# Kernel tuning notes

Hardware: AMD Instinct MI355X
Metric: run time of the kernel (lower is better)

Reference implementation:

```python
import jax, jax.numpy as jnp
from jax import lax

D_MODEL = 1024
BATCH = 2
SEQ = 8192
DEPTH = 2
DEC_BATCH = 32
DEC_SEQ = 4
PAST_LEN = 8192
PAGE_SIZE = 128

N_A_LAYERS = DEPTH // 2
N_B_LAYERS = DEPTH - N_A_LAYERS
GDN_HEADS = 8
GDN_DK = 128
GDN_DV = 128
GDN_QK_DIM = GDN_HEADS * GDN_DK
GDN_V_DIM = GDN_HEADS * GDN_DV
GDN_CONV_DIM = 2 * GDN_QK_DIM + GDN_V_DIM
GDN_PROJ = GDN_CONV_DIM + GDN_V_DIM + 2 * GDN_HEADS
CONV_W = 4
GDN_CHUNK = 64
NSA_HEADS = 16
NSA_KV_HEADS = 4
NSA_HPG = NSA_HEADS // NSA_KV_HEADS
NSA_DH = D_MODEL // NSA_HEADS
CMP_BLOCK = 32
CMP_STRIDE = 16
CMP_HIDDEN = NSA_DH
SEL_BLOCK = 64
N_SEL = 16
WINDOW = 512
Q_BLOCK = 128
NSA_QG = NSA_HEADS * NSA_DH + 3 * NSA_HEADS
NSA_KV_PROJ = 6 * NSA_KV_HEADS * NSA_DH
PEER_HEADS = 8
PEER_DQ = 256
PEER_HALF = PEER_DQ // 2
N_KEYS = 128
N_EXPERTS = N_KEYS * N_KEYS
PEER_TOPK = 16
PEER_TOKEN_BLOCK = 128
EPS = 1e-6
NEG = -1e30
BIG = 1e30


def rmsnorm(x, gain):
    xf = x.astype(jnp.float32)
    y = xf * lax.rsqrt(jnp.mean(xf * xf, axis=-1, keepdims=True) + EPS)
    return (y * gain.astype(jnp.float32)).astype(x.dtype)


def l2norm(x):
    xf = x.astype(jnp.float32)
    return xf * lax.rsqrt(jnp.sum(xf * xf, axis=-1, keepdims=True) + EPS)


def masked_softmax(s, mask):
    s = jnp.where(mask, s, NEG)
    m = jnp.max(s, axis=-1, keepdims=True)
    p = jnp.exp(s - m) * mask
    return p / jnp.maximum(jnp.sum(p, axis=-1, keepdims=True), 1e-30)


def alibi_slopes():
    h = jnp.arange(1, NSA_HEADS + 1, dtype=jnp.float32)
    return jnp.exp2(-8.0 * h / NSA_HEADS).reshape(NSA_KV_HEADS, NSA_HPG)


def short_conv(u, buf0, w):
    L = u.shape[1]
    buf = jnp.concatenate([buf0.astype(u.dtype), u], axis=1)
    y = sum(buf[:, i:i + L] * w[i] for i in range(CONV_W))
    return jax.nn.silu(y), buf[:, L:]


def gated_delta_rule(q, k, v, g, beta, s0):
    Bsz, L, H, DK = q.shape
    C = GDN_CHUNK if L % GDN_CHUNK == 0 else L
    n = L // C

    def chunks(t):
        t = t.reshape((Bsz, n, C, H) + t.shape[3:])
        return jnp.moveaxis(t, (1, 3), (0, 2))

    qc, kc, vc, gc, bc = chunks(q), chunks(k), chunks(v), chunks(g), chunks(beta)
    gcum = jnp.cumsum(gc, axis=-1)
    idx = jnp.arange(C)
    lower = idx[:, None] >= idx[None, :]
    strict = idx[:, None] > idx[None, :]
    diff = gcum[..., :, None] - gcum[..., None, :]
    decay = jnp.where(lower, jnp.exp(jnp.where(lower, diff, 0.0)), 0.0)
    kb = kc * bc[..., None]
    a_mat = jnp.where(strict, jnp.einsum('nbhik,nbhjk->nbhij', kb, kc) * decay, 0.0)
    eye = jnp.eye(C, dtype=jnp.float32)
    t_mat = lax.linalg.triangular_solve(eye + a_mat, jnp.broadcast_to(eye, a_mat.shape),
                                        left_side=True, lower=True, unit_diagonal=True)
    u = t_mat @ (vc * bc[..., None])
    w = t_mat @ (kb * jnp.exp(gcum)[..., None])
    qk = jnp.where(lower, jnp.einsum('nbhik,nbhjk->nbhij', qc, kc) * decay, 0.0)

    def step(S, xs):
        q_i, k_i, u_i, w_i, g_i, qk_i = xs
        v_new = u_i - w_i @ S
        o = (q_i * jnp.exp(g_i)[..., None]) @ S + qk_i @ v_new
        g_last = g_i[..., -1]
        k_dec = k_i * jnp.exp(g_last[..., None] - g_i)[..., None]
        S = S * jnp.exp(g_last)[..., None, None] + jnp.einsum('bhck,bhcv->bhkv', k_dec, v_new)
        return S, o

    S, o = lax.scan(step, s0, (qc, kc, u, w, gcum, qk))
    o = jnp.moveaxis(o, (0, 2), (1, 3)).reshape(Bsz, L, H, v.shape[-1])
    return o, S


def gdn_mixer(h, s0, conv0, w_in, conv_w, a_log, dt_bias, o_gain, w_out):
    B, L, _ = h.shape
    proj = h @ w_in
    qkv, conv_state = short_conv(proj[..., :GDN_CONV_DIM], conv0, conv_w)
    z = proj[..., GDN_CONV_DIM:GDN_CONV_DIM + GDN_V_DIM].reshape(B, L, GDN_HEADS, GDN_DV)
    a = proj[..., GDN_CONV_DIM + GDN_V_DIM:GDN_CONV_DIM + GDN_V_DIM + GDN_HEADS].astype(jnp.float32)
    b = proj[..., GDN_CONV_DIM + GDN_V_DIM + GDN_HEADS:].astype(jnp.float32)
    q = l2norm(qkv[..., :GDN_QK_DIM].reshape(B, L, GDN_HEADS, GDN_DK)) * (GDN_DK ** -0.5)
    k = l2norm(qkv[..., GDN_QK_DIM:2 * GDN_QK_DIM].reshape(B, L, GDN_HEADS, GDN_DK))
    v = qkv[..., 2 * GDN_QK_DIM:].reshape(B, L, GDN_HEADS, GDN_DV).astype(jnp.float32)
    g = -jnp.exp(a_log.astype(jnp.float32)) * jax.nn.softplus(a + dt_bias.astype(jnp.float32))
    beta = jax.nn.sigmoid(b)
    o, s_new = gated_delta_rule(q, k, v, g, beta, s0.astype(jnp.float32))
    o = rmsnorm(o, o_gain) * jax.nn.silu(z.astype(jnp.float32))
    return o.reshape(B, L, GDN_V_DIM).astype(h.dtype) @ w_out, s_new, conv_state


def peer(h, w_q, sub_keys, u, v):
    shape = h.shape
    flat = h.reshape(-1, D_MODEL)
    n = flat.shape[0]
    blk = PEER_TOKEN_BLOCK
    nb = -(-n // blk)
    flat = jnp.pad(flat, ((0, nb * blk - n), (0, 0))).reshape(nb, blk, D_MODEL)

    def block(hb):
        q = (hb @ w_q).reshape(blk, PEER_HEADS, 2, PEER_HALF)
        s = jnp.einsum('thpd,hpkd->thpk', q, sub_keys, preferred_element_type=jnp.float32)
        s1, i1 = lax.top_k(s[:, :, 0], PEER_TOPK)
        s2, i2 = lax.top_k(s[:, :, 1], PEER_TOPK)
        cand = (s1[..., :, None] + s2[..., None, :]).reshape(blk, PEER_HEADS, PEER_TOPK * PEER_TOPK)
        cidx = (i1[..., :, None] * N_KEYS + i2[..., None, :]).reshape(blk, PEER_HEADS, PEER_TOPK * PEER_TOPK)
        top_s, pos = lax.top_k(cand, PEER_TOPK)
        eidx = jnp.take_along_axis(cidx, pos, axis=-1)
        gate = jax.nn.softmax(top_s, axis=-1)
        ue = u[eidx]
        ve = v[eidx]
        act = jax.nn.gelu(jnp.einsum('td,thkd->thk', hb, ue, preferred_element_type=jnp.float32))
        return jnp.einsum('thk,thkd->td', (gate * act).astype(ve.dtype), ve,
                          preferred_element_type=jnp.float32)

    out = lax.map(block, flat).reshape(nb * blk, D_MODEL)[:n]
    return out.reshape(shape).astype(h.dtype)


def shared_kv_rows(x, kv_ln, kv_w, k_gain):
    B, L, _ = x.shape
    kv = (rmsnorm(x, kv_ln) @ kv_w).reshape(B, L, 6, NSA_KV_HEADS, NSA_DH)
    k_sel = rmsnorm(kv[:, :, 2], k_gain[1])
    k_win = rmsnorm(kv[:, :, 4], k_gain[2])
    rows = jnp.stack([kv[:, :, 0], kv[:, :, 1], k_sel, kv[:, :, 3]], axis=2)
    win = jnp.stack([k_win, kv[:, :, 5]], axis=2)
    return rows, win


def compress(seq, w1, pe, w2):
    B, T, G, Dh = seq.shape
    n_chunk = T // CMP_STRIDE
    c = seq[:, :n_chunk * CMP_STRIDE].reshape(B, n_chunk, CMP_STRIDE, G, Dh)
    first = jnp.einsum('bcrgd,rdh->bcgh', c, w1[:CMP_STRIDE])
    second = jnp.einsum('bcrgd,rdh->bcgh', c, w1[CMP_STRIDE:])
    pe_term = jnp.einsum('rd,rdh->h', pe, w1)
    hid = jax.nn.gelu(first[:, :-1] + second[:, 1:] + pe_term)
    return jnp.einsum('bcgh,hd->bcgd', hid, w2)


def nsa_context(rows, win_all, win_pos0, q_block, band_len, k_gain, phi_w1, phi_pe, phi_w2):
    B, T = rows.shape[:2]
    k_cmp = rmsnorm(compress(rows[:, :, 0], phi_w1[0], phi_pe[0], phi_w2[0]), k_gain[0])
    v_cmp = compress(rows[:, :, 1], phi_w1[1], phi_pe[1], phi_w2[1])
    n_cmp = k_cmp.shape[1]
    cmp_start = jnp.arange(n_cmp, dtype=jnp.int32) * CMP_STRIDE
    cmp_end = cmp_start + CMP_BLOCK - 1
    n_sel = -(-T // SEL_BLOCK)
    sel = jnp.pad(rows[:, :, 2:], ((0, 0), (0, n_sel * SEL_BLOCK - T), (0, 0), (0, 0), (0, 0)))
    sel = sel.reshape(B, n_sel, SEL_BLOCK, 2, NSA_KV_HEADS, NSA_DH).transpose(3, 0, 4, 1, 2, 5)
    sel_start = jnp.arange(n_sel, dtype=jnp.int32) * SEL_BLOCK
    overlap = ((cmp_start[:, None] < sel_start[None, :] + SEL_BLOCK)
               & (cmp_end[:, None] >= sel_start[None, :])).astype(jnp.float32)
    return (k_cmp, v_cmp, cmp_end, sel[0], sel[1], overlap,
            win_all[:, :, 0], win_all[:, :, 1], win_pos0, q_block, band_len)


def nsa_mixer(h, pos0, ctx, w_qg, q_gain, w_out):
    k_cmp, v_cmp, cmp_end, k_sel, v_sel, overlap, k_win, v_win, win_pos0, q_block, band_len = ctx
    B, L, _ = h.shape
    G, HPG, DH = NSA_KV_HEADS, NSA_HPG, NSA_DH
    nb = L // q_block
    proj = h @ w_qg
    q = rmsnorm(proj[..., :NSA_HEADS * DH].reshape(B, L, G, HPG, DH), q_gain)
    gates = jax.nn.sigmoid(proj[..., NSA_HEADS * DH:].astype(jnp.float32)).reshape(B, L, 3, G, HPG)
    q_b = q.reshape(B, nb, q_block, G, HPG, DH).swapaxes(0, 1)
    g_b = gates.reshape(B, nb, q_block, 3, G, HPG).swapaxes(0, 1)
    t_b = (pos0 + jnp.arange(L, dtype=jnp.int32)).reshape(nb, q_block)
    starts = jnp.arange(nb, dtype=jnp.int32) * q_block
    slopes = alibi_slopes()[None, None, :, :, None]
    n_sel = k_sel.shape[2]
    k_top = min(N_SEL, n_sel)
    blk_ids = jnp.arange(n_sel, dtype=jnp.int32)
    bi = jnp.arange(B)[:, None, None, None]
    gi = jnp.arange(G)[None, None, :, None]
    scale = NSA_DH ** -0.5

    def block(args):
        qq, gg, tt, st = args
        dist_c = (tt[:, None] - cmp_end[None, :]).astype(jnp.float32)
        s_c = jnp.einsum('bqgnd,bcgd->bqgnc', qq, k_cmp, preferred_element_type=jnp.float32) * scale
        s_c = s_c - slopes * dist_c[None, :, None, None, :]
        p_c = masked_softmax(s_c, (dist_c >= 0)[None, :, None, None, :])
        o_c = jnp.einsum('bqgnc,bcgd->bqgnd', p_c.astype(v_cmp.dtype), v_cmp,
                         preferred_element_type=jnp.float32)
        imp = jnp.einsum('bqgnc,cj->bqgj', p_c, overlap)
        cur = tt // SEL_BLOCK
        forced = ((blk_ids[None] == 0) | (blk_ids[None] == cur[:, None])
# ... rest of the reference not shown
```

## Files before the change

### kernel.hip

```cpp
#include <hip/hip_runtime.h>
#include <cstdio>
#include <cstdint>

constexpr int DM = 1024, PB = 2, PT = 8192, SB = 32, SL = 4, PAST = 8192, PAGE = 128;
constexpr int MP = PB * PT;
constexpr int MS = SB * SL;
constexpr int MTOK = MP + MS;
constexpr int GH = 8, GDK = 128, GDV = 128, GCONV = 3072, GPROJ = 4112, CHUNK = 64, NCH = PT / CHUNK;
constexpr int NH = 16, NG = 4, HPG = 4, DH = 64, NQG = 1072, NKV = 1536, NKVQ = 2816, NKVQ_REAL = 2608;
constexpr int WINDOW = 512, NSELP = 128, NSELS = 129, NCMP = 511;
constexpr int PEH = 8, PEDQ = 256, PEHALF = 128, NKEYS = 128, NEXP = 16384, PETOP = 16;
constexpr int NPAGES = PAST / PAGE;
constexpr float EPS = 1e-6f;

constexpr size_t O_YP = 0;
constexpr size_t O_YS = O_YP + (size_t)MP * DM;
constexpr size_t O_KVP = O_YS + (size_t)MS * DM;
constexpr size_t O_WINP = O_KVP + (size_t)MP * 1024;
constexpr size_t O_GDNP = O_WINP + (size_t)PB * 512 * 512;
constexpr size_t O_CONVP = O_GDNP + (size_t)PB * GH * 128 * 128;
constexpr size_t O_KVS = O_CONVP + (size_t)PB * 3 * GCONV;
constexpr size_t O_WINS = O_KVS + (size_t)MS * 1024;
constexpr size_t O_GDNS = O_WINS + (size_t)SB * 512 * 512;
constexpr size_t O_CONVS = O_GDNS + (size_t)SB * GH * 128 * 128;
// ... 18 lines not shown
constexpr size_t WS_PROJ = al(WS_XNB + (size_t)MTOK * DM * 2);
constexpr size_t WS_GW = al(WS_PROJ + (size_t)MTOK * 4096 * 2);
constexpr size_t WS_GQ = WS_GW + (size_t)2048 * 64 * 128 * 2;
constexpr size_t WS_GKT = WS_GQ + (size_t)2048 * 64 * 128 * 2;
constexpr size_t WS_GQK = WS_GKT + (size_t)2048 * 64 * 128 * 2;
constexpr size_t WS_GU = WS_GQK + (size_t)2048 * 64 * 64 * 2;
constexpr size_t WS_GDEC = WS_GU + (size_t)2048 * 64 * 128 * 4;
constexpr size_t WS_OGDN = al(WS_GDEC + 2048 * 4);
constexpr size_t WS_OG = al(WS_OGDN + (size_t)MTOK * DM * 4);
constexpr size_t WS_XS = al(WS_OG + (size_t)MTOK * DM * 2);
constexpr size_t WS_QPEER = al(WS_XS + (size_t)MTOK * DM * 4);
constexpr size_t WS_PEI = al(WS_QPEER + (size_t)MTOK * 2048 * 2);
constexpr size_t WS_PEG = al(WS_PEI + (size_t)MTOK * 128 * 4);
constexpr size_t WS_KVQ = al(WS_PEG + (size_t)MTOK * 128 * 4);
constexpr size_t WS_KSEL = al(WS_KVQ + (size_t)MTOK * NKVQ * 4);
constexpr size_t WS_VSELT = WS_KSEL + (size_t)PB * NG * PT * 64 * 2;
constexpr size_t WS_KWIN = WS_VSELT + (size_t)PB * NG * PT * 64 * 2;
constexpr size_t WS_VWINT = WS_KWIN + (size_t)PB * NG * PT * 64 * 2;
constexpr size_t WS_KCMP = WS_VWINT + (size_t)PB * NG * PT * 64 * 2;
constexpr size_t WS_VCMPT = WS_KCMP + (size_t)PB * NG * 512 * 64 * 2;
constexpr size_t WS_SKCMP = WS_VCMPT + (size_t)PB * NG * 512 * 64 * 2;
constexpr size_t WS_SVCMPT = WS_SKCMP + (size_t)SB * NG * 512 * 64 * 2;
constexpr size_t WS_SKWIN = WS_SVCMPT + (size_t)SB * NG * 512 * 64 * 2;
constexpr size_t WS_SVWINT = WS_SKWIN + (size_t)SB * NG * 544 * 64 * 2;
constexpr size_t WS_SNEW = WS_SVWINT + (size_t)SB * NG * 544 * 64 * 2;
constexpr size_t WS_QN = al(WS_SNEW + (size_t)SB * 4 * 2 * 4 * 64 * 4);
constexpr size_t WS_GATES = al(WS_QN + (size_t)MTOK * 1024 * 2);
constexpr size_t WS_OACC = al(WS_GATES + (size_t)MTOK * 48 * 4);
constexpr size_t WS_CKA = al(WS_OACC + (size_t)MTOK * DM * 4);
constexpr size_t WS_W1BD = al(WS_CKA + (size_t)65536 * 2048 * 2);
constexpr size_t WS_FS = al(WS_W1BD + (size_t)256 * 2048 * 2);
constexpr size_t WS_PA = al(WS_FS + (size_t)65536 * 256 * 4);
constexpr size_t WS_SSQ = al(WS_PA + (size_t)MTOK * 8 * 64 * 4);
constexpr size_t WS_END = al(WS_SSQ + (size_t)MTOK * 8 * 4);

constexpr int RING_BYTES = 143360;
constexpr int LDSCTL_OFF = RING_BYTES, MISC_OFF = LDSCTL_OFF + 320;
constexpr int LDS_BYTES = 147456;

#define GAS __attribute__((address_space(1)))
#define LAS __attribute__((address_space(3)))
typedef unsigned short bf16;
typedef unsigned v4u __attribute__((ext_vector_type(4)));
typedef unsigned v2u __attribute__((ext_vector_type(2)));
typedef float f32x4 __attribute__((ext_vector_type(4)));
typedef float f32x2 __attribute__((ext_vector_type(2)));
typedef short bf16x8 __attribute__((ext_vector_type(8)));
typedef GAS unsigned gu32;
#define RLX_AGENT __ATOMIC_RELAXED, __HIP_MEMORY_SCOPE_AGENT
#define LDS_WAIT() asm volatile("s_waitcnt lgkmcnt(0)" ::: "memory")
#define VM_WAIT() asm volatile("s_waitcnt vmcnt(0)" ::: "memory")

__device__ __forceinline__ unsigned f2bf(float f) { unsigned u = __builtin_bit_cast(unsigned, f); return (u + 0x7fffu + ((u >> 16) & 1u)) >> 16; }
typedef __bf16 hwbf16x2 __attribute__((ext_vector_type(2)));
__device__ __forceinline__ unsigned pk2(float lo, float hi) { const f32x2 v = {lo, hi}; return __builtin_bit_cast(unsigned, __builtin_convertvector(v, hwbf16x2)); }
__device__ __forceinline__ float bf2f(unsigned b) { return __builtin_bit_cast(float, b << 16); }
__device__ __forceinline__ float bflo(unsigned w) { return __builtin_bit_cast(float, w << 16); }
__device__ __forceinline__ float bfhi(unsigned w) { return __builtin_bit_cast(float, w & 0xffff0000u); }
#ifndef USE_PERMSWAP
#define USE_PERMSWAP 1
#endif
template <int CTRL> __device__ __forceinline__ float dpp_f(float x) { return __builtin_bit_cast(float, __builtin_amdgcn_update_dpp(0, __builtin_bit_cast(int, x), CTRL, 0xF, 0xF, true)); }
template <int CTRL> __device__ __forceinline__ unsigned dpp_u(unsigned x) { return (unsigned)__builtin_amdgcn_update_dpp(0, (int)x, CTRL, 0xF, 0xF, true); }
#define DPP_XOR1 0xB1
#define DPP_XOR2 0x4E
#define DPP_HMIR 0x141
#define DPP_MIR 0x140
// ... 441 lines not shown
        for (int it = gw; it < NITEMS; it += NGW) {
            int r = it;
            if (r < I_IN) {
                const int kb = r / 128, nb = r % 128, k0 = 64 * kb, n0 = 32 * nb; const float* W = FIN(8); const float* gain = FIN(7);
#pragma unroll 8
                for (int i = 0; i < 32; ++i) { const int kk = 2 * i + (F.lane >> 5); scr[kk * 33 + (F.lane & 31)] = W[(size_t)(k0 + kk) * GPROJ + n0 + (F.lane & 31)] * gain[k0 + kk]; }
                LDS_WAIT(); asm volatile("" ::: "memory");
                const int c = F.lane & 7;
#pragma unroll
                for (int j = 0; j < 4; ++j) { const int n = (F.lane >> 3) + 8 * j; const LAS float* s = scr + (8 * c) * 33 + n;
                    v4u o; o.x = pk2(s[0 * 33], s[1 * 33]); o.y = pk2(s[2 * 33], s[3 * 33]); o.z = pk2(s[4 * 33], s[5 * 33]); o.w = pk2(s[6 * 33], s[7 * 33]);
                    *(v4u*)(WSP(bf16, WS_WIN_T) + (size_t)(n0 + n) * DM + k0 + 8 * c) = o; }
                LDS_WAIT(); asm volatile("" ::: "memory");
                continue; }
            r -= I_IN;
            if (r < I_OA) { p0_transpose_item(FIN(13), 1024, WSP(bf16, WS_WOA_T), 0, nullptr, scr, r, F.lane); continue; } r -= I_OA;
            if (r < I_KV) { p0_transpose_item(FIN(15), NKV, WSP(bf16, WS_WKVQ_T), 0, FIN(14), scr, r, F.lane); continue; } r -= I_KV;
            if (r < I_QG) { p0_transpose_item(FIN(21), NQG, WSP(bf16, WS_WKVQ_T), NKV, FIN(20), scr, r, F.lane); continue; } r -= I_QG;
            if (r < I_OB) { p0_transpose_item(FIN(23), 1024, WSP(bf16, WS_WOB_T), 0, nullptr, scr, r, F.lane); continue; } r -= I_OB;
            if (r < I_PQ) { p0_transpose_item(FIN(25), 2048, WSP(bf16, WS_WPQ_T), 0, FIN(24), scr, r, F.lane); continue; } r -= I_PQ;
            p0_transpose_item(FIN(25) + (size_t)1024 * 2048, 2048, WSP(bf16, WS_WPQ_T) + (size_t)2048 * 1024, 0, FIN(24) + 1024, scr, r, F.lane);
        }
        for (int i = gt; i < (NKVQ - NKVQ_REAL) * DM / 8; i += NGT) ((v4u*)(WSP(bf16, WS_WKVQ_T) + (size_t)NKVQ_REAL * DM))[i] = (v4u){0u, 0u, 0u, 0u};
        for (int i = gt; i < 16 * 1024; i += NGT) { const int j = i >> 10, k = i & 1023; WSP(float, WS_WAB)[i] = FIN(7)[k] * FIN(8)[(size_t)k * GPROJ + 4096 + j]; }
    }
    for (int m = gw; m < MTOK; m += NGW) rms_row_to_bf16(xin_row(F, m), WSP(bf16, WS_XNA) + (size_t)m * DM, F.lane);
    {
        if (F.G != 256) peer_tables_to_fp8(F, (size_t)gt, (size_t)NGT);
        const f32x4* sk = (const f32x4*)FIN(26); v4u* dk = (v4u*)WSP(bf16, WS_SUBK);
        for (int i = gt; i < 2 * 8 * 2 * 128 * 128 / 8; i += NGT) { const f32x4 a = sk[2 * i], b = sk[2 * i + 1]; v4u w; w.x = pk2(a.x, a.y); w.y = pk2(a.z, a.w); w.z = pk2(b.x, b.y); w.w = pk2(b.z, b.w); dk[i] = w; }
    }
    for (int i = gt; i < 2 * 64 * 2048; i += NGT) { const int kv = i >> 17, hh = (i >> 11) & 63, k = i & 2047;
        WSP(bf16, WS_W1T)[i] = (bf16)f2bf(FIN(17)[((size_t)kv * 2048 + k) * 64 + hh]); }
    for (int it = gw; it < 128; it += NGW) { const int kv = it >> 6, h = it & 63; float s = 0.f;
        for (int k = F.lane; k < 2048; k += 64) s += FIN(18)[(size_t)kv * 2048 + k] * FIN(17)[((size_t)kv * 2048 + k) * 64 + h];
        s = wave_sum(s); if (F.lane == 0) WSP(float, WS_PETERM)[it] = s; }
    {
        bf16* wbd = WSP(bf16, WS_W1BD);
        for (int i = gt; i < 256 * 2048; i += NGT) { const int n = i >> 11, col = i & 2047, kv = n >> 7, sec = (n >> 6) & 1, hh = n & 63;
            float v = 0.f; if ((col >> 10) == kv) { const int k = col & 1023, r = (k >> 6) + 16 * sec, d = k & 63; v = FIN(17)[(((size_t)kv * 32 + r) * 64 + d) * 64 + hh]; }
            wbd[i] = (bf16)f2bf(v); }
    }
    {
        const f32x4* src = (const f32x4*)FIN(3); f32x4* dst = (f32x4*)(F.out + O_WINS);
        const int per_b = 508 * 512 / 4;
        for (int i = gt; i < SB * per_b; i += NGT) { const int b = i / per_b, r = i % per_b; dst[(size_t)b * (512 * 512 / 4) + r] = src[(size_t)b * (512 * 512 / 4) + 4 * 512 / 4 + r]; }
    }
    for (int i = gt; i < SB * NG * 544 * 64; i += NGT) {
        const int d = i & 63, r = (i >> 6) % 544, bg = (i >> 6) / 544, g = bg & 3, b = bg >> 2;
        if (r < 512) { const float* cw = FIN(3) + (((size_t)b * 512 + r) * 2) * 256 + g * 64 + d;
            WSP(bf16, WS_SKWIN)[i] = (bf16)f2bf(cw[0]);
            WSP(bf16, WS_SVWINT)[((size_t)bg * 64 + d) * 544 + r] = (bf16)f2bf(cw[256]); }
        else if (r >= 516) { WSP(bf16, WS_SKWIN)[i] = 0; WSP(bf16, WS_SVWINT)[((size_t)bg * 64 + d) * 544 + r] = 0; }
    }
}

constexpr int P2_QS = 0, P2_KS = 17408, P2_KBGT = 34816, P2_VBT = 53248, P2_AM = 71680, P2_TB = 89088, P2_G = 98304, P2_TF = 99328, P2_XF = 116736;
constexpr int QS_LD = 136, KT_LD = 72, AM_LD = 68, TB_LD = 72;

__device__ __forceinline__ float softplus_f(float x) { return fmaxf(x, 0.f) + __logf(1.f + __expf(-fabsf(x))); }

__device__ __forceinline__ void p2_chunk(Frame& F, int unit) {
    const int c = unit & 127, h = (unit >> 7) & 7, b = unit >> 10;
    const int t0 = c * CHUNK, lane = F.lane, w = F.wave, fr = lane & 15, fq = lane >> 4;
    LAS unsigned char* L = F.lds; asm volatile("" : "+v"(L));
    LAS bf16* qs = (LAS bf16*)(L + P2_QS); LAS bf16* ks = (LAS bf16*)(L + P2_KS);
// ... 234 lines not shown
    {
#pragma unroll
        for (int pp = 0; pp < 4; ++pp) { const int pr = 4 * w + pp, which = pr >> 4, i = (pr >> 2) & 3, j = pr & 3;
            const LAS float* x = Y + ((which == 0 ? 1 : 0) * 4 + i) * 128; const LAS float* y = Y + (1 * 4 + j) * 128;
            float s = x[lane] * y[lane] + x[64 + lane] * y[64 + lane]; s = wave_sum(s); if (lane == 0) DOT[pr] = s; }
    }
    __syncthreads();
    float g_[4], be[4], gc[4];
#pragma unroll
    for (int i = 0; i < 4; ++i) { g_[i] = AB[8 + i]; be[i] = AB[12 + i]; gc[i] = AB[16 + i]; }
    float Tm[4][4];
    {
        float A[4][4];
#pragma unroll
        for (int i = 0; i < 4; ++i)
#pragma unroll
            for (int j = 0; j < 4; ++j) A[i][j] = (i > j) ? be[i] * DOT[i * 4 + j] * expf(gc[i] - gc[j]) : 0.f;
#pragma unroll
        for (int cc = 0; cc < 4; ++cc)
#pragma unroll
            for (int i = 0; i < 4; ++i) { float acc = (i == cc) ? 1.f : 0.f;
#pragma unroll
                for (int j = 0; j < 4; ++j) if (j < i) acc -= A[i][j] * Tm[j][cc];
                Tm[i][cc] = acc; }
    }
    {
        const int i = tid >> 7, x = tid & 127; float su = 0.f, sw = 0.f;
#pragma unroll
        for (int j = 0; j < 4; ++j) { su += Tm[i][j] * Y[(2 * 4 + j) * 128 + x] * be[j]; sw += Tm[i][j] * Y[(1 * 4 + j) * 128 + x] * be[j] * expf(gc[j]); }
        U[i * 128 + x] = su; W[i * 128 + x] = sw;
    }
    __syncthreads();
    const float* S0 = FIN(4) + ((size_t)bs * GH + h) * 128 * 128;
    float qs_acc;
    {
        const int i = tid >> 7, dv = tid & 127; float p = 0.f, qq = 0.f;
        const LAS float* wr = W + i * 128; const LAS float* qr = Y + (0 * 4 + i) * 128;
#pragma unroll 16
        for (int dk = 0; dk < 128; ++dk) { const float s = S0[(size_t)dk * 128 + dv]; p += wr[dk] * s; qq += qr[dk] * s; }
        VN[i * 128 + dv] = U[i * 128 + dv] - p; qs_acc = qq * expf(gc[i]);
    }
    __syncthreads();
    {
        const int i = tid >> 7, dv = tid & 127; float o = qs_acc;
#pragma unroll
        for (int j = 0; j < 4; ++j) if (j <= i) o += DOT[16 + i * 4 + j] * expf(gc[i] - gc[j]) * VN[j * 128 + dv];
        WSP(bf16, WS_OGDN)[(row0 + i) * DM + h * 128 + dv] = (bf16)f2bf(o);
    }
    {
        const int dv = tid & 127, dg = tid >> 7; const float el = expf(gc[3]);
        float kd[4], vn[4];
#pragma unroll
        for (int j = 0; j < 4; ++j) { kd[j] = expf(gc[3] - gc[j]); vn[j] = VN[j * 128 + dv]; }
        float* So = F.out + O_GDNS + ((size_t)bs * GH + h) * 128 * 128;
#pragma unroll 8
        for (int dk = dg * 32; dk < dg * 32 + 32; ++dk) { float s = S0[(size_t)dk * 128 + dv] * el;
#pragma unroll
            for (int j = 0; j < 4; ++j) s += Y[(1 * 4 + j) * 128 + dk] * kd[j] * vn[j];
            So[(size_t)dk * 128 + dv] = s; }
    }
    (void)g_;
    __syncthreads();
}

constexpr int P3_S = 0;
constexpr int P3_VN = 16384;
__device__ __forceinline__ void p3_scan(Frame& F, int bh, int s) {
    const int lane = F.lane, w = F.wave, fr = lane & 15, fq = lane >> 4;
    const int b = bh >> 3, h = bh & 7;
    LAS bf16* Sl = (LAS bf16*)(F.lds + P3_S); LAS bf16* Vl = (LAS bf16*)(F.lds + P3_VN);
    const bf16* GW = WSP(bf16, WS_GW); const bf16* GQ = WSP(bf16, WS_GQ); const bf16* GKT = WSP(bf16, WS_GKT); const bf16* GQK = WSP(bf16, WS_GQK);
    const bf16* GU = WSP(bf16, WS_GU); const float* GDEC = WSP(float, WS_GDEC);
    bf16* OG = WSP(bf16, WS_OGDN);
    f32x4 Sacc[2];
#pragma unroll
    for (int n = 0; n < 2; ++n) { Sacc[n] = (f32x4){0.f, 0.f, 0.f, 0.f}; v2u z = {0u, 0u}; *(LAS v2u*)(Sl + (n * 16 + fr) * 136 + 16 * w + 4 * fq) = z; }
    __syncthreads();
    const int m = w & 3;
    struct P3Ops { bf16x8 a1[4], ak0, ak1; v4u x0, x1; float dec; };
    P3Ops R0, R1, R2;
#define P3_FETCH(R, cc) do { const size_t ch_ = (size_t)bh * NCH + (cc); \
        const bf16* p1_ = (w < 4 ? GW : GQ) + ch_ * 8192 + (size_t)(m * 4 * 64 + lane) * 8;        \
        _Pragma("unroll") for (int k_ = 0; k_ < 4; ++k_) R.a1[k_] = ld8(p1_ + 512 * k_); \
        const bf16* pk_ = GKT + ch_ * 8192 + (size_t)(w * 2 * 64 + lane) * 8; R.ak0 = ld8(pk_); R.ak1 = ld8(pk_ + 512); \
        const unsigned char* px_ = w < 4 ? (const unsigned char*)(GU + ch_ * 8192 + ((size_t)(s * 4 + m) * 64 + lane) * 8) : (const unsigned char*)(GQK + ch_ * 4096 + (size_t)(m * 2 * 64 + lane) * 8); \
        R.x0 = *(const v4u*)px_; R.x1 = *(const v4u*)(px_ + (w < 4 ? 0 : 1024));        \
        R.dec = GDEC[ch_]; } while (0)
#define P3_STEP(R, c) do { \
        f32x4 acc[2]; \
        _Pragma("unroll") for (int n = 0; n < 2; ++n) { acc[n] = (f32x4){0.f, 0.f, 0.f, 0.f}; \
            _Pragma("unroll") for (int k = 0; k < 4; ++k) acc[n] = MFMA16(R.a1[k], ld8l(Sl + (n * 16 + fr) * 136 + 32 * k + 8 * fq), acc[n]); } \
        if (w < 4) { _Pragma("unroll") for (int n = 0; n < 2; ++n) { const unsigned ua_ = n == 0 ? R.x0.x : R.x0.z, ub_ = n == 0 ? R.x0.y : R.x0.w; const f32x4 vn = (f32x4){bflo(ua_), bfhi(ua_), bflo(ub_), bfhi(ub_)} - acc[n]; v2u o; o.x = pk2(vn[0], vn[1]); o.y = pk2(vn[2], vn[3]); \
// ... 352 lines not shown
#pragma unroll 1
    for (int rr = 0; rr < 8; ++rr) {
        const int tl = 8 * w + rr, t = t0 + tl, row = b * PT + t;
        f32x4 v[6], q[4]; const f32x4 gl = {bflo(ngl.x), bfhi(ngl.x), bflo(ngl.y), bfhi(ngl.y)};
#pragma unroll
        for (int sidx = 0; sidx < 6; ++sidx) v[sidx] = (f32x4){bflo(nv[sidx].x), bfhi(nv[sidx].x), bflo(nv[sidx].y), bfhi(nv[sidx].y)};
#pragma unroll
        for (int i = 0; i < 4; ++i) q[i] = (f32x4){bflo(nq[i].x), bfhi(nq[i].x), bflo(nq[i].y), bfhi(nq[i].y)};
        PP_FETCH(rr + 1);
        const f32x4 ks = rms64x4(v[2]) * kg1, kw = rms64x4(v[4]) * kg2;
        f32x4* okv = (f32x4*)(F.out + O_KVP + (size_t)row * 1024) + lane;
        okv[0] = v[0]; okv[64] = v[1]; okv[128] = ks; okv[192] = v[3];
        if (t >= PT - WINDOW) { f32x4* owin = (f32x4*)(F.out + O_WINP + ((size_t)b * 512 + (t - (PT - WINDOW))) * 512) + lane; owin[0] = kw; owin[64] = v[5]; }
        const size_t kidx = (((size_t)b * NG + g) * PT + t) * 64 + d4;
        *(v2u*)(WSP(bf16, WS_KSEL) + kidx) = pk4(ks); *(v2u*)(WSP(bf16, WS_KWIN) + kidx) = pk4(kw);
#pragma unroll
        for (int j = 0; j < 4; ++j) { vt[((0 * 4 + g) * 64 + d4 + j) * 72 + tl] = (bf16)f2bf(v[3][j]); vt[((1 * 4 + g) * 64 + d4 + j) * 72 + tl] = (bf16)f2bf(v[5][j]); }
        bf16* qn = WSP(bf16, WS_QN) + (size_t)row * 1024 + g * 64 + d4;
#pragma unroll
        for (int i = 0; i < 4; ++i) *(v2u*)(qn + i * 256) = pk4(rms64x4(q[i]) * qg);
        if (lane < 12) *(f32x4*)(WSP(float, WS_GATES) + (size_t)row * 48 + 4 * lane) = (f32x4){sigmoid_f(gl.x), sigmoid_f(gl.y), sigmoid_f(gl.z), sigmoid_f(gl.w)};
    }
#undef PP_FETCH
    __syncthreads();
    {
        const int which = F.tid >> 8, gd = F.tid & 255;
        bf16* dst = WSP(bf16, which == 0 ? WS_VSELT : WS_VWINT) + (((size_t)b * NG * 64 + gd) * PT + t0);
        const LAS bf16* src = vt + ((which * 256 + gd) * 72);
#pragma unroll
        for (int i = 0; i < 8; ++i) *(v4u*)(dst + 8 * i) = *(const LAS v4u*)(src + 8 * i);
    }
    __syncthreads();
}
__device__ __forceinline__ void pp_sample_row(Frame& F, int sr) {
    const int lane = F.lane, bs = sr >> 2, i = sr & 3, row = MP + sr;
    const float kg1 = FIN(16)[64 + lane], kg2 = FIN(16)[128 + lane], qg = FIN(22)[lane] * QSCALE;
    const bf16* kvq = WSP(bf16, WS_KVQ) + (size_t)row * NKVQ;
    float* okv = F.out + O_KVS + (size_t)sr * 1024;
    float* owin = F.out + O_WINS + ((size_t)bs * 512 + 508 + i) * 512;
#pragma unroll
    for (int g = 0; g < 4; ++g) {
        const float v0 = bf2f(kvq[0 * 256 + g * 64 + lane]), v1 = bf2f(kvq[1 * 256 + g * 64 + lane]), v2 = bf2f(kvq[2 * 256 + g * 64 + lane]);
        const float v3 = bf2f(kvq[3 * 256 + g * 64 + lane]), v4 = bf2f(kvq[4 * 256 + g * 64 + lane]), v5 = bf2f(kvq[5 * 256 + g * 64 + lane]);
        const float ks = v2 * rms64(v2) * kg1, kw = v4 * rms64(v4) * kg2;
        okv[0 * 256 + g * 64 + lane] = v0; okv[1 * 256 + g * 64 + lane] = v1; okv[2 * 256 + g * 64 + lane] = ks; okv[3 * 256 + g * 64 + lane] = v3;
        owin[g * 64 + lane] = kw; owin[256 + g * 64 + lane] = v5;
        const size_t bg = (size_t)bs * NG + g;
        WSP(bf16, WS_SKWIN)[(bg * 544 + 512 + i) * 64 + lane] = (bf16)f2bf(kw);
        WSP(bf16, WS_SVWINT)[(bg * 64 + lane) * 544 + 512 + i] = (bf16)f2bf(v5);
        float* sn = WSP(float, WS_SNEW) + (((size_t)bs * 4 + i) * 2) * 256 + g * 64 + lane;
        sn[0] = ks; sn[256] = v3;
    }
    pp_q_row(F, row, kvq, qg);
}

struct RowPPrompt { static constexpr bool BF = true; const bf16* base; __device__ __forceinline__ const bf16* operator()(int t) const { return base + (size_t)t * NKVQ; } };
struct RowPSample { static constexpr bool BF = false; const float* cache; const int* pt; __device__ __forceinline__ const float* operator()(int t) const { return cache + ((size_t)pt[t >> 7] * PAGE + (t & 127)) * 1024; } };
template <class RowP> __device__ __forceinline__ bf16x8 rowp_frag(const RowP& rowp, int t, int off) {
    if constexpr (RowP::BF) return ld8(rowp(t) + off);
    else { const float* rp = rowp(t) + off; return cvt8(*(const f32x4*)rp, *(const f32x4*)(rp + 4)); }
}
__device__ __forceinline__ void compress_finish(Frame& F, const f32x4 (&acc)[4], int kv, int blk, bf16* KC, bf16* VCT) {
    const int lane = F.lane, fr = lane & 15, fq = lane >> 4;
    const float* pet = WSP(float, WS_PETERM) + kv * 64;
    bf16x8 hb[2];
#pragma unroll
    for (int s = 0; s < 2; ++s) { f32x4 h0, h1;
#pragma unroll
        for (int r = 0; r < 4; ++r) { h0[r] = gelu_tanh(acc[2 * s][r] + pet[16 * (2 * s) + 4 * fq + r]); h1[r] = gelu_tanh(acc[2 * s + 1][r] + pet[16 * (2 * s + 1) + 4 * fq + r]); }
        hb[s] = cvt8(h0, h1); }
    const float* w2 = FIN(19) + (size_t)kv * 64 * 64;
    f32x4 o[4];
#pragma unroll
    for (int dt = 0; dt < 4; ++dt) { o[dt] = (f32x4){0.f, 0.f, 0.f, 0.f};
#pragma unroll
        for (int s = 0; s < 2; ++s) { f32x4 a0, a1;
#pragma unroll
            for (int jj = 0; jj < 4; ++jj) { a0[jj] = w2[(size_t)(16 * (2 * s) + 4 * fq + jj) * 64 + 16 * dt + fr]; a1[jj] = w2[(size_t)(16 * (2 * s + 1) + 4 * fq + jj) * 64 + 16 * dt + fr]; }
            o[dt] = MFMA16(cvt8(a0, a1), hb[s], o[dt]); } }
    if (kv == 0) {
        float ss = 0.f;
#pragma unroll
        for (int dt = 0; dt < 4; ++dt) ss += (o[dt][0] * o[dt][0] + o[dt][1] * o[dt][1]) + (o[dt][2] * o[dt][2] + o[dt][3] * o[dt][3]);
        ss = x32_sum(x16_sum(ss));
        const float rstd = frsq(ss * (1.f / 64.f) + EPS);
        const float* kg0 = FIN(16);
        if (blk < NCMP) {
#pragma unroll
            for (int dt = 0; dt < 4; ++dt) { const int d = 16 * dt + 4 * fq; v2u ov; ov.x = pk2(o[dt][0] * rstd * kg0[d], o[dt][1] * rstd * kg0[d + 1]); ov.y = pk2(o[dt][2] * rstd * kg0[d + 2], o[dt][3] * rstd * kg0[d + 3]);
                *(v2u*)(KC + (size_t)blk * 64 + d) = ov; }
        } else {
#pragma unroll
            for (int dt = 0; dt < 4; ++dt) *(v2u*)(KC + (size_t)blk * 64 + 16 * dt + 4 * fq) = (v2u){0u, 0u};
        }
    } else {
#pragma unroll
        for (int dt = 0; dt < 4; ++dt)
#pragma unroll
            for (int r = 0; r < 4; ++r) VCT[(size_t)(16 * dt + 4 * fq + r) * 512 + blk] = (blk < NCMP) ? (bf16)f2bf(o[dt][r]) : (bf16)0;
    }
}

template <class RowP>
__device__ __forceinline__ void compress_part(Frame& F, const RowP& rowp, int kv, int j, int r_lo, int r_hi, f32x4 (&acc)[4]) {
    const int lane = F.lane, fr = lane & 15, fq = lane >> 4;
    const bf16* W1 = WSP(bf16, WS_W1T) + (size_t)kv * 64 * 2048 + (size_t)fr * 2048 + 8 * fq;
    const int blk = 16 * j + fr;
#pragma unroll
    for (int mt = 0; mt < 4; ++mt) acc[mt] = (f32x4){0.f, 0.f, 0.f, 0.f};
#pragma unroll 2
    for (int r = r_lo; r < r_hi; ++r) {
        int t = 16 * blk + r; t = t < PAST ? t : PAST - 1;
// ... 661 lines not shown
#ifndef REPY
#define REPY 0
#endif
#ifndef REP_MASK
#define REP_MASK 0u
#endif
#define PHASE(k, ...) if (IN(k)) { _Pragma("unroll 1") for (int rep_ = 0; rep_ < (int)((REP_MASK >> (k)) & 1u) + 1; ++rep_) { if (rep_) xcd_barrier(bar); __VA_ARGS__ } } SEAM(k);
    PHASE(0, p0_prologue(F);)
    if (IN(1) && F.G != 256) { for (int task = F.bid; task < 512; task += F.G) fs_direct_task(F, task); }
    if (IN(1) && IN(2) && F.G != 256) xcd_barrier(bar);
    PHASE(2, gemm_all(F, WSP(bf16, WS_XNA), WSP(bf16, WS_WIN_T), 4096, FnBf16{WSP(bf16, WS_PROJ), 4096});)
    PHASE(3, for (int u = F.bid; u < 2048 + 256; u += F.G) { if (u < 2048) p2_chunk(F, u); else p2_sample(F, u - 2048); })
    PHASE(4, if (F.G == 256) { const int x = F.bid & 7, idx = F.bid >> 3;
                 if (idx < 8) p3_scan(F, x * 2 + (idx >> 2), idx & 3);
                 else { const int j = (idx - 8) * 8 + x;
                        const size_t n8 = (size_t)2 * NEXP * DM / 8; const int p0 = j < 128 ? 6 * j : 768 + 13 * (j - 128), p1 = p0 + (j < 128 ? 6 : 13);
                        peer_tables_to_fp8(F, (size_t)F.tid, (size_t)512, n8 * p0 / 1600, n8 * p1 / 1600);
                        __syncthreads();
                        for (int task = j; task < 512; task += 192) fs_direct_task(F, task); } }
             else { for (int u = F.bid; u < 64; u += F.G) p3_scan(F, u >> 2, u & 3); })
    PHASE(5, p4_rows(F, gw, NGW);
             for (int id = gw; id < 8192; id += NGW) compress_sample(F, id);)
    PHASE(6, gemm_all(F, WSP(bf16, WS_OG), WSP(bf16, WS_WOA_T), 1024, FnResid{WSP(float, WS_XS), FIN(0), FIN(1)});)
    PHASE(7, for (int r = gw; r < MTOK; r += NGW) rms_row_to_bf16(WSP(float, WS_XS) + (size_t)r * DM, WSP(bf16, WS_XNB) + (size_t)r * DM, F.lane);)
    PHASE(8, gemm_all(F, WSP(bf16, WS_XNB), WSP(bf16, WS_WPQ_T), 2048, FnBf16{WSP(bf16, WS_QPEER), 2048});)
    PHASE(9, p8_phase(F, 0);)
    int pg_slice = F.bid & 7, pg_first = (F.bid >> 3) * 8 + F.wave, pg_stride = ((F.G - (F.bid & 7) + 7) >> 3) * 8;
#define PEER_GROUPS() do { if (MISC[8 + 3] != 0u && (F.G & 7) == 0) { const unsigned c_ = xb_ld(&barw[XB_XCNT(F.lane & 15)]); const bool ok_ = (F.lane & 15) < 8 ? c_ == (unsigned)(F.G >> 3) : c_ == 0u; \
        if (__builtin_amdgcn_ballot_w64(ok_) == ~0ull && bar.x < 8u) { pg_slice = (int)bar.x; pg_first = (int)MISC[8 + 2] * 8 + F.wave; pg_stride = F.G; } } } while (0)
    PHASE(10, PEER_GROUPS(); p9u_wave(F, 0, pg_slice, pg_first, pg_stride);)
    PHASE(11, PEER_GROUPS(); p9v_wave(F, 0, pg_slice, pg_first, pg_stride, 0);)
    PHASE(12, gemm_all(F, WSP(bf16, WS_XNA), WSP(bf16, WS_WKVQ_T), NKVQ, FnKvq{WSP(bf16, WS_KVQ), WSP(float, WS_SSQ)});)
    PHASE(13, for (int u = F.bid; u < 256; u += F.G) pp_prompt_tile(F, u);
              if (F.G == 256) { compress_prompt_split(F, F.bid * 2 + (F.wave >> 2)); if (F.wave == 7 && F.bid < MS) pp_sample_row(F, F.bid); }
              else { for (int r = gw; r < MS; r += NGW) pp_sample_row(F, r); for (int id = gw; id < 512; id += NGW) compress_prompt(F, id); })
    PHASE(14, if (F.G == 256) {
                  _Pragma("unroll 1") for (int q_ = 0; q_ < 1 + REPX; ++q_) { if (F.bid < 128) nsa_sample_wg(F, F.bid); }
                  __syncthreads();
                  { const int i_ = F.bid >> 3;
                    if (i_ < 16) { nsa_wg(F, F.bid & 7, i_); nsa_wg(F, F.bid & 7, 31 - i_); } else { nsa_wg(F, F.bid & 7, 16 + i_); nsa_wg(F, F.bid & 7, 79 - i_); } }
              } else { for (int id = gw; id < 128 + 4096; id += NGW) { if (id < 128) nsa_unit<true>(F, id); else nsa_unit<false>(F, id - 128); } })
    PHASE(15, gemm_all(F, WSP(bf16, WS_OG), WSP(bf16, WS_WOB_T), 1024, FnResid{WSP(float, WS_XS), WSP(float, WS_XS), WSP(float, WS_XS) + (size_t)MP * DM});)
    PHASE(16, for (int r = gw; r < MTOK; r += NGW) rms_row_to_bf16(WSP(float, WS_XS) + (size_t)r * DM, WSP(bf16, WS_XNB) + (size_t)r * DM, F.lane);)
    PHASE(17, gemm_all(F, WSP(bf16, WS_XNB), WSP(bf16, WS_WPQ_T) + (size_t)2048 * 1024, 2048, FnBf16{WSP(bf16, WS_QPEER), 2048});)
    PHASE(18, p8_phase(F, 1);)
    PHASE(19, PEER_GROUPS(); p9u_wave(F, 1, pg_slice, pg_first, pg_stride);)
    PHASE(20, PEER_GROUPS(); p9v_wave(F, 1, pg_slice, pg_first, pg_stride, 1);)
#undef IN
#undef SEAM
}

extern "C" void kernel_launch(void* const* d_in, const int* in_sizes, int n_in, void* d_out, int out_size, void* d_ws, size_t ws_size, hipStream_t stream) {
    static int grid = 0;
    if (grid == 0) {
        if (n_in != 29 || (size_t)out_size != O_END || ws_size < WS_END) { fprintf(stderr, "kernel_launch: unexpected shapes n_in %d out %d ws %zu (need %zu)\n", n_in, out_size, ws_size, (size_t)WS_END); grid = -1; return; }
        int dev = 0, cus = 0, per_cu = 0;
        if (hipGetDevice(&dev) != hipSuccess || hipDeviceGetAttribute(&cus, hipDeviceAttributeMultiprocessorCount, dev) != hipSuccess) { grid = -1; return; }
        if (hipFuncSetAttribute((const void*)mk_fwd, hipFuncAttributeMaxDynamicSharedMemorySize, LDS_BYTES) != hipSuccess) { fprintf(stderr, "kernel_launch: hipFuncSetAttribute failed\n"); grid = -1; return; }
        if (hipOccupancyMaxActiveBlocksPerMultiprocessor(&per_cu, (const void*)mk_fwd, 512, LDS_BYTES) != hipSuccess || per_cu < 1) fprintf(stderr, "kernel_launch: occupancy query reports %d\n", per_cu);
        (void)hipGetLastError();
        grid = cus;
    }
    if (grid < 0) return;
    if (hipMemsetAsync((char*)d_ws + WS_CTL, 0, CTL_BYTES, stream) != hipSuccess) return;
    Args a{};
    for (int i = 0; i < 29; ++i) a.in[i] = (const float*)d_in[i];
    a.out = (float*)d_out; a.ws = (unsigned char*)d_ws;
// ... 10 lines not shown
```

Baseline: 2.517 ms.

## Stage GDN state in LDS, prepack PEER W2 fragments, split sample-row prep across waves

The sample GDN step now copies the 128x128 state into LDS once. It splits the W·S and q·S products across four thread groups, then reduces the partial sums through LDS. This replaces repeated strided global reads of S0 done twice. The PEER second-layer weight is pre-converted to bf16 in MFMA fragment order during setup, so each lane does one vector load instead of eight scattered fp32 loads plus a conversion. In the fused-grid path, sample-row NSA preparation is spread across all eight waves (per group, per head block and for the gates) instead of running on a single wave. This costs extra LDS traffic and one more barrier.

```diff
diff --git a/kernel.hip b/kernel.hip
--- a/kernel.hip
+++ b/kernel.hip
@@ -74,7 +74,8 @@
 constexpr size_t WS_FS = al(WS_W1BD + (size_t)256 * 2048 * 2);
 constexpr size_t WS_PA = al(WS_FS + (size_t)65536 * 256 * 4);
 constexpr size_t WS_SSQ = al(WS_PA + (size_t)MTOK * 8 * 64 * 4);
-constexpr size_t WS_END = al(WS_SSQ + (size_t)MTOK * 8 * 4);
+constexpr size_t WS_W2F = al(WS_SSQ + (size_t)MTOK * 8 * 4);
+constexpr size_t WS_END = al(WS_W2F + 2 * 4 * 2 * 64 * 8 * 2);
 
 constexpr int RING_BYTES = 143360;
 constexpr int LDSCTL_OFF = RING_BYTES, MISC_OFF = LDSCTL_OFF + 320;
@@ -582,6 +583,8 @@
     }
     for (int i = gt; i < 2 * 64 * 2048; i += NGT) { const int kv = i >> 17, hh = (i >> 11) & 63, k = i & 2047;
         WSP(bf16, WS_W1T)[i] = (bf16)f2bf(FIN(17)[((size_t)kv * 2048 + k) * 64 + hh]); }
+    for (int i = gt; i < 2 * 4 * 2 * 64 * 8; i += NGT) { const int e = i & 7, ln = (i >> 3) & 63, sx = (i >> 9) & 1, dt = (i >> 10) & 3, kv = i >> 12, fr_ = ln & 15, fq_ = ln >> 4;
+        WSP(bf16, WS_W2F)[i] = (bf16)f2bf(FIN(19)[((size_t)kv * 64 + 16 * (2 * sx + (e >> 2)) + 4 * fq_ + (e & 3)) * 64 + 16 * dt + fr_]); }
     for (int it = gw; it < 128; it += NGW) { const int kv = it >> 6, h = it & 63; float s = 0.f;
         for (int k = F.lane; k < 2048; k += 64) s += FIN(18)[(size_t)kv * 2048 + k] * FIN(17)[((size_t)kv * 2048 + k) * 64 + h];
         s = wave_sum(s); if (F.lane == 0) WSP(float, WS_PETERM)[it] = s; }
@@ -882,32 +885,46 @@
     }
     __syncthreads();
     const float* S0 = FIN(4) + ((size_t)bs * GH + h) * 128 * 128;
+    const int dv = tid & 127, dg = tid >> 7;
+    LAS float* SL = (LAS float*)(L + 32768);
+#pragma unroll 16
+    for (int r = 0; r < 32; ++r) SL[(32 * dg + r) * 128 + dv] = S0[(size_t)(32 * dg + r) * 128 + dv];
+    LAS float* PP = (LAS float*)(L + 16384); LAS float* PQ = (LAS float*)(L + 16384 + 8192);
+    {
+        float pp[4] = {0.f, 0.f, 0.f, 0.f}, qp[4] = {0.f, 0.f, 0.f, 0.f};
+#pragma unroll
+        for (int r = 0; r < 32; ++r) { const int dk = 32 * dg + r; const float sv = SL[dk * 128 + dv];
+#pragma unroll
+            for (int i = 0; i < 4; ++i) { pp[i] += W[i * 128 + dk] * sv; qp[i] += Y[(0 * 4 + i) * 128 + dk] * sv; } }
+#pragma unroll
+        for (int i = 0; i < 4; ++i) { PP[(dg * 4 + i) * 128 + dv] = pp[i]; PQ[(dg * 4 + i) * 128 + dv] = qp[i]; }
+    }
+    __syncthreads();
     float qs_acc;
     {
-        const int i = tid >> 7, dv = tid & 127; float p = 0.f, qq = 0.f;
-        const LAS float* wr = W + i * 128; const LAS float* qr = Y + (0 * 4 + i) * 128;
-#pragma unroll 16
-        for (int dk = 0; dk < 128; ++dk) { const float s = S0[(size_t)dk * 128 + dv]; p += wr[dk] * s; qq += qr[dk] * s; }
+        const int i = tid >> 7;
+        const float p = (PP[(0 * 4 + i) * 128 + dv] + PP[(1 * 4 + i) * 128 + dv]) + (PP[(2 * 4 + i) * 128 + dv] + PP[(3 * 4 + i) * 128 + dv]);
+        const float qq = (PQ[(0 * 4 + i) * 128 + dv] + PQ[(1 * 4 + i) * 128 + dv]) + (PQ[(2 * 4 + i) * 128 + dv] + PQ[(3 * 4 + i) * 128 + dv]);
         VN[i * 128 + dv] = U[i * 128 + dv] - p; qs_acc = qq * expf(gc[i]);
     }
     __syncthreads();
     {
-        const int i = tid >> 7, dv = tid & 127; float o = qs_acc;
+        const int i = tid >> 7; float o = qs_acc;
 #pragma unroll
         for (int j = 0; j < 4; ++j) if (j <= i) o += DOT[16 + i * 4 + j] * expf(gc[i] - gc[j]) * VN[j * 128 + dv];
         WSP(bf16, WS_OGDN)[(row0 + i) * DM + h * 128 + dv] = (bf16)f2bf(o);
     }
     {
-        const int dv = tid & 127, dg = tid >> 7; const float el = expf(gc[3]);
+        const float el = expf(gc[3]);
         float kd[4], vn[4];
 #pragma unroll
         for (int j = 0; j < 4; ++j) { kd[j] = expf(gc[3] - gc[j]); vn[j] = VN[j * 128 + dv]; }
         float* So = F.out + O_GDNS + ((size_t)bs * GH + h) * 128 * 128;
-#pragma unroll 8
-        for (int dk = dg * 32; dk < dg * 32 + 32; ++dk) { float s = S0[(size_t)dk * 128 + dv] * el;
-#pragma unroll
-            for (int j = 0; j < 4; ++j) s += Y[(1 * 4 + j) * 128 + dk] * kd[j] * vn[j];
-            So[(size_t)dk * 128 + dv] = s; }
+#pragma unroll
+        for (int r = 0; r < 32; ++r) { const int dk = 32 * dg + r; float sv = SL[dk * 128 + dv] * el;
+#pragma unroll
+            for (int j = 0; j < 4; ++j) sv += Y[(1 * 4 + j) * 128 + dk] * kd[j] * vn[j];
+            So[(size_t)dk * 128 + dv] = sv; }
     }
     (void)g_;
     __syncthreads();
@@ -1326,14 +1343,14 @@
     }
     __syncthreads();
 }
-__device__ __forceinline__ void pp_sample_row(Frame& F, int sr) {
+__device__ __forceinline__ void pp_sample_row(Frame& F, int sr, int part = -1) {
     const int lane = F.lane, bs = sr >> 2, i = sr & 3, row = MP + sr;
     const float kg1 = FIN(16)[64 + lane], kg2 = FIN(16)[128 + lane], qg = FIN(22)[lane] * QSCALE;
     const bf16* kvq = WSP(bf16, WS_KVQ) + (size_t)row * NKVQ;
     float* okv = F.out + O_KVS + (size_t)sr * 1024;
     float* owin = F.out + O_WINS + ((size_t)bs * 512 + 508 + i) * 512;
 #pragma unroll
-    for (int g = 0; g < 4; ++g) {
+    for (int g = 0; g < 4; ++g) { if (part >= 0 && part != g) continue;
         const float v0 = bf2f(kvq[0 * 256 + g * 64 + lane]), v1 = bf2f(kvq[1 * 256 + g * 64 + lane]), v2 = bf2f(kvq[2 * 256 + g * 64 + lane]);
         const float v3 = bf2f(kvq[3 * 256 + g * 64 + lane]), v4 = bf2f(kvq[4 * 256 + g * 64 + lane]), v5 = bf2f(kvq[5 * 256 + g * 64 + lane]);
         const float ks = v2 * rms64(v2) * kg1, kw = v4 * rms64(v4) * kg2;
@@ -1345,7 +1362,10 @@
         float* sn = WSP(float, WS_SNEW) + (((size_t)bs * 4 + i) * 2) * 256 + g * 64 + lane;
         sn[0] = ks; sn[256] = v3;
     }
-    pp_q_row(F, row, kvq, qg);
+    bf16* qn = WSP(bf16, WS_QN) + (size_t)row * 1024;
+#pragma unroll 4
+    for (int hd = 0; hd < 16; ++hd) { if (part >= 0 && (hd >> 2) != part - 4) continue; const float v = bf2f(kvq[NKV + hd * 64 + lane]); qn[hd * 64 + lane] = (bf16)f2bf(v * rms64(v) * qg); }
+    if ((part < 0 || part == 7) && lane < 48) WSP(float, WS_GATES)[(size_t)row * 48 + lane] = sigmoid_f(bf2f(kvq[NKV + 1024 + lane]));
 }
 
 struct RowPPrompt { static constexpr bool BF = true; const bf16* base; __device__ __forceinline__ const bf16* operator()(int t) const { return base + (size_t)t * NKVQ; } };
@@ -1363,15 +1383,12 @@
 #pragma unroll
         for (int r = 0; r < 4; ++r) { h0[r] = gelu_tanh(acc[2 * s][r] + pet[16 * (2 * s) + 4 * fq + r]); h1[r] = gelu_tanh(acc[2 * s + 1][r] + pet[16 * (2 * s + 1) + 4 * fq + r]); }
         hb[s] = cvt8(h0, h1); }
-    const float* w2 = FIN(19) + (size_t)kv * 64 * 64;
+    const bf16* w2f = WSP(bf16, WS_W2F) + (size_t)kv * 4096 + lane * 8;
     f32x4 o[4];
 #pragma unroll
     for (int dt = 0; dt < 4; ++dt) { o[dt] = (f32x4){0.f, 0.f, 0.f, 0.f};
 #pragma unroll
-        for (int s = 0; s < 2; ++s) { f32x4 a0, a1;
-#pragma unroll
-            for (int jj = 0; jj < 4; ++jj) { a0[jj] = w2[(size_t)(16 * (2 * s) + 4 * fq + jj) * 64 + 16 * dt + fr]; a1[jj] = w2[(size_t)(16 * (2 * s + 1) + 4 * fq + jj) * 64 + 16 * dt + fr]; }
-            o[dt] = MFMA16(cvt8(a0, a1), hb[s], o[dt]); } }
+        for (int s = 0; s < 2; ++s) o[dt] = MFMA16(ld8(w2f + (dt * 2 + s) * 512), hb[s], o[dt]); }
     if (kv == 0) {
         float ss = 0.f;
 #pragma unroll
@@ -2099,7 +2116,7 @@
     PHASE(11, PEER_GROUPS(); p9v_wave(F, 0, pg_slice, pg_first, pg_stride, 0);)
     PHASE(12, gemm_all(F, WSP(bf16, WS_XNA), WSP(bf16, WS_WKVQ_T), NKVQ, FnKvq{WSP(bf16, WS_KVQ), WSP(float, WS_SSQ)});)
     PHASE(13, for (int u = F.bid; u < 256; u += F.G) pp_prompt_tile(F, u);
-              if (F.G == 256) { compress_prompt_split(F, F.bid * 2 + (F.wave >> 2)); if (F.wave == 7 && F.bid < MS) pp_sample_row(F, F.bid); }
+              if (F.G == 256) { compress_prompt_split(F, F.bid * 2 + (F.wave >> 2)); if (F.bid < MS) pp_sample_row(F, F.bid, F.wave); }
               else { for (int r = gw; r < MS; r += NGW) pp_sample_row(F, r); for (int id = gw; id < 512; id += NGW) compress_prompt(F, id); })
     PHASE(14, if (F.G == 256) {
                   _Pragma("unroll 1") for (int q_ = 0; q_ < 1 + REPX; ++q_) { if (F.bid < 128) nsa_sample_wg(F, F.bid); }
```

New measurement: 2.488 ms. Within noise of the previous version (-1.1%).
